# Kernel optimization log

Measured on AMD Instinct MI355X. Metric: run time of the kernel, lower is better.

The kernel has to match this reference:

```python
"""One layer of a Hymba-style hybrid decoder trunk with parallel head groups.

Per layer i:
  hn   = RMSNorm(h)
  proj = hn @ w_in[i]  -> columns split into [q | k | v | z | xBC | dt]
  head group A: causal sliding-window (128) grouped-query attention with rotary q/k
                and learned per-head attention sinks, computed in banded 128-blocks
  head group B: Mamba-2 SSD mixer (causal depthwise conv on xBC, grouped B/C,
                chunked scan, D skip, SiLU(z) gate + gated RMSNorm)
  h = h + concat([A, B]) @ w_o[i]
  h = h + ConvGLU(RMSNorm(h))   (up-proj -> causal depthwise conv width 3 -> SiLU gate -> down-proj)
  h = h + sigmoid(h @ Wg + bg) * (p[i] @ Wp)   (per-layer input embedding)
out = RMSNorm(h)

Inputs: x (BATCH, SEQ, D_MODEL) f32, p (DEPTH, BATCH, SEQ, PLE_DIM) f32,
positions (BATCH, SEQ) int32, per-layer parameters stacked over DEPTH.
Output: (BATCH, SEQ, D_MODEL).
"""
import math
import jax
import jax.numpy as jnp
from jax import lax

D_MODEL = 4096
BATCH = 1
SEQ = 16384
DEPTH = 1

PLE_DIM = 256
D_MIX = D_MODEL
D_ATTN = D_MIX // 2
D_SSM = D_MIX - D_ATTN
HEAD_DIM = 64
N_Q_HEADS = D_ATTN // HEAD_DIM
N_KV_HEADS = N_Q_HEADS // 8
Q_PER_KV = N_Q_HEADS // N_KV_HEADS
WINDOW = 128
ROPE_THETA = 10000.0
SSM_HEAD_DIM = 64
N_SSM_HEADS = D_SSM // SSM_HEAD_DIM
SSM_STATE = 128
SSM_GROUPS = 8
HEADS_PER_GROUP = N_SSM_HEADS // SSM_GROUPS
SSM_CONV = 4
CHUNK = 128
D_FF = ((8 * D_MODEL // 3 + 255) // 256) * 256
FFN_CONV = 3
EPS = 1e-6

Q_COLS = N_Q_HEADS * HEAD_DIM
KV_COLS = N_KV_HEADS * HEAD_DIM
XBC_COLS = D_SSM + 2 * SSM_GROUPS * SSM_STATE
D_IN_PROJ = Q_COLS + 2 * KV_COLS + D_SSM + XBC_COLS + N_SSM_HEADS
SPLITS = [Q_COLS, Q_COLS + KV_COLS, Q_COLS + 2 * KV_COLS, Q_COLS + 2 * KV_COLS + D_SSM,
          Q_COLS + 2 * KV_COLS + D_SSM + XBC_COLS]


def rms_norm(x, g):
    xf = x.astype(jnp.float32)
    y = xf * lax.rsqrt(jnp.mean(xf * xf, axis=-1, keepdims=True) + EPS)
    return (y * g.astype(jnp.float32)).astype(x.dtype)


def causal_dwconv(x, w, b):
    K = w.shape[0]
    S = x.shape[1]
    xp = jnp.pad(x, ((0, 0), (K - 1, 0), (0, 0)))
    w = w.astype(x.dtype)
    y = xp[:, 0:S] * w[0]
    for k in range(1, K):
        y = y + xp[:, k:k + S] * w[k]
    return y + b.astype(x.dtype)


def rope(x, positions):
    half = x.shape[-1] // 2
    inv_freq = ROPE_THETA ** (-jnp.arange(half, dtype=jnp.float32) / half)
    ang = positions.astype(jnp.float32)[..., None] * inv_freq
    cos = jnp.cos(ang)[:, :, None, :]
    sin = jnp.sin(ang)[:, :, None, :]
    xf = x.astype(jnp.float32)
    x1, x2 = xf[..., :half], xf[..., half:]
    return jnp.concatenate([x1 * cos - x2 * sin, x2 * cos + x1 * sin], axis=-1).astype(x.dtype)


def sliding_window_attention(q, k, v, sinks):
    B, S = q.shape[0], q.shape[1]
    nb = S // WINDOW
    qb = q.reshape(B, nb, WINDOW, N_KV_HEADS, Q_PER_KV, HEAD_DIM)

    def band(t):
        tp = jnp.pad(t, ((0, 0), (WINDOW, 0), (0, 0), (0, 0)))
        tp = tp.reshape(B, nb + 1, WINDOW, N_KV_HEADS, HEAD_DIM)
        return jnp.concatenate([tp[:, :-1], tp[:, 1:]], axis=2)

    kb, vb = band(k), band(v)
    scores = jnp.einsum('bnqkgd,bnskd->bnkgqs', qb, kb,
                        preferred_element_type=jnp.float32) * (HEAD_DIM ** -0.5)
    qi = jnp.arange(WINDOW)[:, None]
    si = jnp.arange(2 * WINDOW)[None, :]
    diff = qi + WINDOW - si
    in_band = (diff >= 0) & (diff < WINDOW)
    key_pos = (jnp.arange(nb)[:, None] - 1) * WINDOW + jnp.arange(2 * WINDOW)[None, :]
    valid = in_band[None] & (key_pos >= 0)[:, None, :]
    scores = jnp.where(valid[None, :, None, None], scores, -jnp.inf)
    sink = jnp.broadcast_to(
        sinks.astype(jnp.float32).reshape(1, 1, N_KV_HEADS, Q_PER_KV, 1, 1),
        scores.shape[:-1] + (1,))
    probs = jax.nn.softmax(jnp.concatenate([scores, sink], axis=-1), axis=-1)[..., :-1]
    out = jnp.einsum('bnkgqs,bnskd->bnqkgd', probs.astype(v.dtype), vb)
    return out.reshape(B, S, N_Q_HEADS * HEAD_DIM)


def ssd_mixer(z, xbc, dt, conv_w, conv_b, dt_bias, a_log, d_skip, norm_g):
    B, S = z.shape[0], z.shape[1]
    f32 = jnp.float32
    G, R, P, N, L = SSM_GROUPS, HEADS_PER_GROUP, SSM_HEAD_DIM, SSM_STATE, CHUNK
    nc = S // L
    xbc = jax.nn.silu(causal_dwconv(xbc, conv_w, conv_b)).astype(f32)
    xs = xbc[..., :D_SSM]
    bm = xbc[..., D_SSM:D_SSM + G * N]
    cm = xbc[..., D_SSM + G * N:]
    dt = jax.nn.softplus(dt.astype(f32) + dt_bias.astype(f32))
    a = -jnp.exp(a_log.astype(f32)).reshape(G, R)
    x = xs.reshape(B, nc, L, G, R, P)
    dtc = dt.reshape(B, nc, L, G, R)
    xdt = x * dtc[..., None]
    bmat = bm.reshape(B, nc, L, G, N)
    cmat = cm.reshape(B, nc, L, G, N)
    a_cs = jnp.cumsum(jnp.moveaxis(dtc * a, 2, -1), axis=-1)
    li = jnp.arange(L)
    causal = li[:, None] >= li[None, :]
    seg = a_cs[..., :, None] - a_cs[..., None, :]
    decay = jnp.exp(jnp.where(causal, seg, -jnp.inf))
    cb = jnp.einsum('bclgn,bcsgn->bcgls', cmat, bmat)
    w_intra = cb[:, :, :, None] * decay
    y_diag = jnp.einsum('bcgrls,bcsgrp->bclgrp', w_intra, xdt)
    decay_to_end = jnp.moveaxis(jnp.exp(a_cs[..., -1:] - a_cs), -1, 2)
    chunk_states = jnp.einsum('bclgn,bclgrp->bcgrpn', bmat, xdt * decay_to_end[..., None])
    chunk_decay = jnp.exp(a_cs[..., -1])

    def step(state, inp):
        s_c, d_c = inp
        return state * d_c[..., None, None] + s_c, state

    init = jnp.zeros((B, G, R, P, N), f32)
    _, prev = lax.scan(step, init, (jnp.moveaxis(chunk_states, 1, 0), jnp.moveaxis(chunk_decay, 1, 0)))
    prev = jnp.moveaxis(prev, 0, 1)
    decay_in = jnp.moveaxis(jnp.exp(a_cs), -1, 2)[..., None]
    y_off = jnp.einsum('bclgn,bcgrpn->bclgrp', cmat, prev) * decay_in
    y = y_diag + y_off + x * d_skip.astype(f32).reshape(G, R)[:, :, None]
    y = y.reshape(B, S, D_SSM) * jax.nn.silu(z.astype(f32))
    return rms_norm(y, norm_g).astype(z.dtype)


def conv_glu_ffn(h, w_up, conv_w, conv_b, w_down):
    u = causal_dwconv(h @ w_up, conv_w, conv_b)
    gate, up = u[..., :D_FF], u[..., D_FF:]
    return (jax.nn.silu(gate) * up) @ w_down


def setup_inputs(seed: int = 0) -> dict:
    key = jax.random.key(seed)
    ks = jax.random.split(key, 24)
    f32 = jnp.float32

    def nrm(k, shape, scale):
        return jax.random.normal(k, shape, f32) * scale

    x = nrm(ks[0], (BATCH, SEQ, D_MODEL), 1.0)
    p = nrm(ks[1], (DEPTH, BATCH, SEQ, PLE_DIM), 1.0)
    positions = jnp.broadcast_to(jnp.arange(SEQ, dtype=jnp.int32), (BATCH, SEQ))
    norm_mix_g = 1.0 + nrm(ks[2], (DEPTH, D_MODEL), 0.02)
    w_in = nrm(ks[3], (DEPTH, D_MODEL, D_IN_PROJ), D_MODEL ** -0.5)
    attn_sinks = nrm(ks[4], (DEPTH, N_Q_HEADS), 0.5)
    ssm_conv_w = nrm(ks[5], (DEPTH, SSM_CONV, XBC_COLS), SSM_CONV ** -0.5)
    ssm_conv_b = nrm(ks[6], (DEPTH, XBC_COLS), 0.02)
    dt0 = jnp.exp(jax.random.uniform(ks[7], (DEPTH, N_SSM_HEADS), f32,
                                     math.log(1e-3), math.log(1e-1)))
    ssm_dt_bias = dt0 + jnp.log(-jnp.expm1(-dt0))
    ssm_a_log = jnp.log(jax.random.uniform(ks[8], (DEPTH, N_SSM_HEADS), f32, 1.0, 16.0))
    ssm_d = 1.0 + nrm(ks[9], (DEPTH, N_SSM_HEADS), 0.1)
    ssm_norm_g = 1.0 + nrm(ks[10], (DEPTH, D_SSM), 0.02)
    w_o = nrm(ks[11], (DEPTH, D_MIX, D_MODEL), D_MIX ** -0.5)
    norm_ffn_g = 1.0 + nrm(ks[12], (DEPTH, D_MODEL), 0.02)
    w_up = nrm(ks[13], (DEPTH, D_MODEL, 2 * D_FF), D_MODEL ** -0.5)
    ffn_conv_w = nrm(ks[14], (DEPTH, FFN_CONV, 2 * D_FF), FFN_CONV ** -0.5)
    ffn_conv_b = nrm(ks[15], (DEPTH, 2 * D_FF), 0.02)
    w_down = nrm(ks[16], (DEPTH, D_FF, D_MODEL), D_FF ** -0.5)
    ple_gate_w = nrm(ks[17], (DEPTH, D_MODEL, D_MODEL), D_MODEL ** -0.5)
    ple_gate_b = nrm(ks[18], (DEPTH, D_MODEL), 0.01)
    ple_proj = nrm(ks[19], (DEPTH, PLE_DIM, D_MODEL), PLE_DIM ** -0.5)
    norm_final_g = 1.0 + nrm(ks[20], (D_MODEL,), 0.02)
    return {'x': x, 'p': p, 'positions': positions, 'norm_mix_g': norm_mix_g, 'w_in': w_in,
            'attn_sinks': attn_sinks, 'ssm_conv_w': ssm_conv_w, 'ssm_conv_b': ssm_conv_b,
            'ssm_dt_bias': ssm_dt_bias, 'ssm_a_log': ssm_a_log, 'ssm_d': ssm_d,
            'ssm_norm_g': ssm_norm_g, 'w_o': w_o, 'norm_ffn_g': norm_ffn_g, 'w_up': w_up,
            'ffn_conv_w': ffn_conv_w, 'ffn_conv_b': ffn_conv_b, 'w_down': w_down,
            'ple_gate_w': ple_gate_w, 'ple_gate_b': ple_gate_b, 'ple_proj': ple_proj,
            'norm_final_g': norm_final_g}


def reference(x, p, positions, norm_mix_g, w_in, attn_sinks, ssm_conv_w, ssm_conv_b,
              ssm_dt_bias, ssm_a_log, ssm_d, ssm_norm_g, w_o, norm_ffn_g, w_up,
              ffn_conv_w, ffn_conv_b, w_down, ple_gate_w, ple_gate_b, ple_proj,
              norm_final_g):
    B, S = x.shape[0], x.shape[1]
    h = x
    for i in range(DEPTH):
        hn = rms_norm(h, norm_mix_g[i])
        proj = hn @ w_in[i]
        q, k, v, z, xbc, dt = jnp.split(proj, SPLITS, axis=-1)
        q = rope(q.reshape(B, S, N_Q_HEADS, HEAD_DIM), positions)
        k = rope(k.reshape(B, S, N_KV_HEADS, HEAD_DIM), positions)
        v = v.reshape(B, S, N_KV_HEADS, HEAD_DIM)
        y_attn = sliding_window_attention(q, k, v, attn_sinks[i])
        y_ssm = ssd_mixer(z, xbc, dt, ssm_conv_w[i], ssm_conv_b[i], ssm_dt_bias[i],
                          ssm_a_log[i], ssm_d[i], ssm_norm_g[i])
        h = h + jnp.concatenate([y_attn, y_ssm], axis=-1) @ w_o[i]
        h = h + conv_glu_ffn(rms_norm(h, norm_ffn_g[i]), w_up[i], ffn_conv_w[i],
                             ffn_conv_b[i], w_down[i])
        gate = jax.nn.sigmoid((h @ ple_gate_w[i] + ple_gate_b[i]).astype(jnp.float32)).astype(h.dtype)
        h = h + gate * (p[i] @ ple_proj[i])
    return rms_norm(h, norm_final_g)
```

## Files before the change

kernel.hip:

```cpp
#include <hip/hip_runtime.h>
#include <cstdio>
#include <cstdint>
#include <cstring>
namespace pg8 {
#define PG8_LAS __attribute__((address_space(3)))
typedef unsigned short bf16_t;
typedef short bf16x8 __attribute__((ext_vector_type(8)));
typedef float f32x4 __attribute__((ext_vector_type(4)));
typedef unsigned u32x4 __attribute__((ext_vector_type(4)));
typedef int i32x4 __attribute__((ext_vector_type(4)));
constexpr int BM = 256, BK = 64, HALF = 128, HTB = HALF * BK * 2  , STAGE_BYTES = 8 * HTB, NXCD = 8, WGM = 8;

__host__ __device__ __forceinline__ int lds_byte(int r, int c) { const int st = (r >> 4) * 2 + (c >> 5), rr = r & 15, cc = c & 31, ob = rr * 64 + cc * 2; return st * 1024 + (ob ^ (((ob >> 9) & 1) << 5)); }
__host__ __device__ __forceinline__ void stage_rc(int b, int& R, int& C) { const int st = b / 1024, sb = b % 1024, swz = sb ^ (((sb >> 9) & 1) << 5); R = (st >> 1) * 16 + swz / 64; C = (st & 1) * 32 + (swz % 64) / 2; }
__host__ __device__ __forceinline__ int perm32(int rho) { const int n = rho >> 4, i = rho & 15; return 8 * (i >> 2) + 4 * n + (i & 3); }

struct Unit { int pm, pn; };
struct Gemm { const bf16_t* A; const bf16_t* Bt; int M, N, K; size_t a_tstep = 0; };

struct StaticOrder {
    int nM, nN, nwg, G, c;
    __host__ __device__ void init(int M, int N, int G_, int c_) { nM = M / BM; nN = N / BM; nwg = nM * nN; G = G_; c = c_; }
    __host__ __device__ bool next(int i, Unit& u) const {
        const long L = (long)i * G + c; if (L >= nwg) return false;
// ... 561 lines not shown
    LAS const unsigned char* bt = lds + SSD_BT; LAS const unsigned char* ct = lds + SSD_CT;
    LAS const float* dtl = (LAS const float*)(lds + SSD_DT) + r * 128; LAS const float* acs = (LAS const float*)(lds + SSD_ACS) + r * 128;
    const float Dh = dskip[hd];
    f32x16 acc[2][2];
#pragma unroll
    for (int i = 0; i < 2; ++i)
#pragma unroll
        for (int j = 0; j < 2; ++j)
#pragma unroll
            for (int e = 0; e < 16; ++e) acc[i][j][e] = 0.f;
    {
        bf16x8 P[2][8]; const bf16_t* pv = PREV + ((size_t)(c * 32 + hd) * 64) * 128;
#pragma unroll
        for (int pt = 0; pt < 2; ++pt)
#pragma unroll
            for (int ks = 0; ks < 8; ++ks) P[pt][ks] = *(const bf16x8*)(pv + (32 * pt + l31) * 128 + 16 * ks + 8 * h);
#pragma unroll
        for (int lt = 0; lt < 2; ++lt) { const int l0 = 32 * (lt ? 3 - lh : lh);
#pragma unroll
            for (int ks = 0; ks < 8; ++ks) { const bf16x8 Cf = lds_row8(ct, l0 + l31, 2 * ks + h);
#pragma unroll
                for (int pt = 0; pt < 2; ++pt) acc[lt][pt] = MFMA32(Cf, P[pt][ks], acc[lt][pt]); }
#pragma unroll
            for (int q4 = 0; q4 < 4; ++q4) { const f32x4 a = *(LAS const f32x4*)(acs + l0 + 8 * q4 + 4 * h);
#pragma unroll
                for (int e = 0; e < 4; ++e) { const float f = __expf(a[e]); acc[lt][0][4 * q4 + e] *= f; acc[lt][1][4 * q4 + e] *= f; } } }
    }
#pragma unroll
    for (int lt = 0; lt < 2; ++lt) {
        const int gl = lt ? 3 - lh : lh, l0 = 32 * gl, lrow = l0 + l31; const float acs_l = acs[lrow];
        for (int st = 0; st <= gl; ++st) { const int s0 = 32 * st;
            f32x16 X;
#pragma unroll
            for (int e = 0; e < 16; ++e) X[e] = 0.f;
#pragma unroll
            for (int ks = 0; ks < 8; ++ks) { const bf16x8 Bf = lds_row8(bt, s0 + l31, 2 * ks + h), Cf = lds_row8(ct, l0 + l31, 2 * ks + h); X = MFMA32(Bf, Cf, X); }
            float w[16];
#pragma unroll
            for (int q4 = 0; q4 < 4; ++q4) { const int sb = s0 + 8 * q4 + 4 * h; const f32x4 as = *(LAS const f32x4*)(acs + sb), ds = *(LAS const f32x4*)(dtl + sb);
#pragma unroll
                for (int e = 0; e < 4; ++e) { const int s = sb + e; float v = X[4 * q4 + e] * __expf(fminf(acs_l - as[e], 0.f)) * ds[e]; v = (s <= lrow) ? v : 0.f; v = (s == lrow) ? v + Dh : v; w[4 * q4 + e] = v; } }
#pragma unroll
            for (int kp = 0; kp < 2; ++kp) { u32x4 pk; pk.x = cvt_pk_bf16(w[8 * kp + 0], w[8 * kp + 1]); pk.y = cvt_pk_bf16(w[8 * kp + 2], w[8 * kp + 3]); pk.z = cvt_pk_bf16(w[8 * kp + 4], w[8 * kp + 5]); pk.w = cvt_pk_bf16(w[8 * kp + 6], w[8 * kp + 7]);
                const bf16x8 Wf = __builtin_bit_cast(bf16x8, pk); const int rowb = s0 + 16 * kp + 4 * h;
#pragma unroll
                for (int pt = 0; pt < 2; ++pt) { const bf16x8 Xf = cat4(lds_tr4(xt, rowb, xc + pt, lane), lds_tr4(xt, rowb + 8, xc + pt, lane)); acc[lt][pt] = MFMA32(Wf, Xf, acc[lt][pt]); } }
        }
    }
    __syncthreads();
    const int row = tid >> 2, qd = tid & 3; const size_t trow = (size_t)(c * 128 + row);
    {
        const bf16_t* zp = Z + trow * DSSM + g * 256 + qd * 64;
#pragma unroll
        for (int j = 0; j < 8; ++j) *(LAS u32x4*)(lds + row * 512 + qd * 128 + j * 16) = *(const u32x4*)(zp + j * 8);
    }
    __syncthreads();
#pragma unroll
    for (int lt = 0; lt < 2; ++lt)
#pragma unroll
        for (int pt = 0; pt < 2; ++pt)
#pragma unroll
            for (int i = 0; i < 16; ++i) { const int l = 32 * (lt ? 3 - lh : lh) + (i & 3) + 8 * (i >> 2) + 4 * h, col = 64 * r + 32 * pt + l31;
                LAS unsigned short* zp = (LAS unsigned short*)(lds + l * 512 + col * 2); const float zv = bf2f(*zp);
                *zp = (unsigned short)(cvt_pk_bf16(acc[lt][pt][i] * silu_f(zv), 0.f) & 0xffffu); }
    __syncthreads();
    {
        bf16_t* op = MIX + trow * DM + g * 256 + qd * 64; float ss = 0.f;
#pragma unroll
        for (int j = 0; j < 8; ++j) { const u32x4 v = *(LAS const u32x4*)(lds + row * 512 + qd * 128 + j * 16); float f[8]; unpack8(v, f);
#pragma unroll
            for (int e = 0; e < 8; ++e) ss += f[e] * f[e];
            *(u32x4*)(op + j * 8) = v; }
        ss += __shfl_xor(ss, 1); ss += __shfl_xor(ss, 2);
        if (qd == 0) unsafeAtomicAdd(rss + trow, ss);
    }
    __syncthreads();
}
constexpr int ATT_K = 0, ATT_V = 32768;
__device__ __forceinline__ unsigned off64(unsigned row, unsigned ch) { return 128u * row + 16u * (ch ^ (row & 7)); }
__device__ __forceinline__ s16x4 lds_tr4_64(LAS const unsigned char* tile, unsigned rowbase, unsigned c32, unsigned lane) {
    const unsigned blk = (lane >> 4) & 1, q = (lane & 15) >> 2, p = lane & 3;
    LAS const unsigned char* a = tile + off64(rowbase + q, 4 * c32 + 2 * blk + (p >> 1)) + 8 * (p & 1);
    return __builtin_bit_cast(s16x4, __builtin_amdgcn_ds_read_tr16_b64_v4i16((LAS s16x4*)a));
}
__device__ __forceinline__ void attn_unit(LAS unsigned char* lds, const bf16_t* Q, const bf16_t* Kb, const bf16_t* V, const float* sinks, bf16_t* MIX, int nb, int kv, int tid, int lane, int wave) {
    const int hq = kv * 8 + wave, h = lane >> 5, l31 = lane & 31;
    bf16x8 Qf[4];
#pragma unroll
    for (int ks = 0; ks < 4; ++ks) Qf[ks] = *(const bf16x8*)(Q + (size_t)(128 * nb + l31) * 2048 + hq * 64 + 16 * ks + 8 * h);
#pragma unroll
    for (int j = 0; j < 4; ++j) { const int idx = tid + 512 * j, row = idx >> 3, ch = idx & 7; int tok = 128 * (nb - 1) + row; tok = tok < 0 ? 0 : tok;
        const size_t go = (size_t)tok * 256 + kv * 64 + ch * 8;
        *(LAS u32x4*)(lds + ATT_K + off64(row, ch)) = *(const u32x4*)(Kb + go);
        *(LAS u32x4*)(lds + ATT_V + off64(row, ch)) = *(const u32x4*)(V + go); }
    __syncthreads();
    const float sink = sinks[hq];
    LAS const unsigned char* kt_ = lds + ATT_K; LAS const unsigned char* vt_ = lds + ATT_V;
    for (int sb = 0; sb < 4; ++sb) {
        const size_t qrow = (size_t)(128 * nb + 32 * sb + l31);
        f32x16 S[5];
#pragma unroll
        for (int rel = 0; rel < 5; ++rel) {
#pragma unroll
            for (int e = 0; e < 16; ++e) S[rel][e] = 0.f;
#pragma unroll
            for (int ks = 0; ks < 4; ++ks) { const bf16x8 Kf = *(LAS const bf16x8*)(kt_ + off64(32 * (sb + rel) + l31, 2 * ks + h)); S[rel] = MFMA32(Kf, Qf[ks], S[rel]); }
        }
        if (sb < 3) {
#pragma unroll
            for (int ks = 0; ks < 4; ++ks) Qf[ks] = *(const bf16x8*)(Q + (qrow + 32) * 2048 + hq * 64 + 16 * ks + 8 * h); }
        float m = -1e30f;
#pragma unroll
        for (int rel = 0; rel < 5; ++rel) { const bool tile_ok = (nb > 0) || (sb + rel >= 4);
#pragma unroll
            for (int i = 0; i < 16; ++i) { const int kr = (i & 3) + 8 * (i >> 2) + 4 * h; bool ok = tile_ok;
                if (rel == 0) ok = ok && (kr > l31);
                if (rel == 4) ok = ok && (kr <= l31);
                const float s = ok ? S[rel][i] * 0.125f : -1e30f; S[rel][i] = s; m = fmaxf(m, s); } }
        m = fmaxf(m, __shfl_xor(m, 32)); m = fmaxf(m, sink);
        float lsum = 0.f;
#pragma unroll
        for (int rel = 0; rel < 5; ++rel)
#pragma unroll
            for (int i = 0; i < 16; ++i) { const float p = __expf(S[rel][i] - m); S[rel][i] = p; lsum += p; }
        lsum += __shfl_xor(lsum, 32); lsum += __expf(sink - m);
        f32x16 O[2];
#pragma unroll
        for (int dt = 0; dt < 2; ++dt)
#pragma unroll
            for (int e = 0; e < 16; ++e) O[dt][e] = 0.f;
#pragma unroll
        for (int rel = 0; rel < 5; ++rel)
#pragma unroll
            for (int kp = 0; kp < 2; ++kp) { u32x4 pk; pk.x = cvt_pk_bf16(S[rel][8 * kp + 0], S[rel][8 * kp + 1]); pk.y = cvt_pk_bf16(S[rel][8 * kp + 2], S[rel][8 * kp + 3]);
                pk.z = cvt_pk_bf16(S[rel][8 * kp + 4], S[rel][8 * kp + 5]); pk.w = cvt_pk_bf16(S[rel][8 * kp + 6], S[rel][8 * kp + 7]);
                const bf16x8 Pf = __builtin_bit_cast(bf16x8, pk); const int rowb = 32 * (sb + rel) + 16 * kp + 4 * h;
#pragma unroll
                for (int dt = 0; dt < 2; ++dt) { const bf16x8 Vf = cat4(lds_tr4_64(vt_, rowb, dt, lane), lds_tr4_64(vt_, rowb + 8, dt, lane)); O[dt] = MFMA32(Vf, Pf, O[dt]); } }
        const float inv = 1.f / lsum;
        bf16_t* op = MIX + qrow * DM + 2048 + hq * 64;
#pragma unroll
        for (int dt = 0; dt < 2; ++dt)
#pragma unroll
            for (int i4 = 0; i4 < 4; ++i4) { f32x4 v; v[0] = O[dt][4 * i4] * inv; v[1] = O[dt][4 * i4 + 1] * inv; v[2] = O[dt][4 * i4 + 2] * inv; v[3] = O[dt][4 * i4 + 3] * inv;
                *(u32x2*)(op + 32 * dt + 8 * i4 + 4 * h) = pack4(v); }
    }
    __syncthreads();
}
typedef int i32x4 __attribute__((ext_vector_type(4)));
__device__ __forceinline__ f32x4 acc_i2f(const f32x4 a) { return __builtin_convertvector(__builtin_bit_cast(i32x4, a), f32x4); }
__device__ __forceinline__ u32x2 pack8_i8(const f32x4 a, const f32x4 b) {
    u32x2 w; w.x = (unsigned)((int)a[0] & 255) | ((unsigned)((int)a[1] & 255) << 8) | ((unsigned)((int)a[2] & 255) << 16) | ((unsigned)(int)a[3] << 24);
    w.y = (unsigned)((int)b[0] & 255) | ((unsigned)((int)b[1] & 255) << 8) | ((unsigned)((int)b[2] & 255) << 16) | ((unsigned)(int)b[3] << 24); return w; }
struct EpiInProj {
    static constexpr bool I8 = false, APERM = false, PERM = false, AFTER_DRAIN = false, HAS_MID = false; int tmid;
    bf16_t *Q, *Kb, *V, *Z, *XBC; float* DT; const float *rs0, *cosT, *sinT, *dt_bias;
    __device__ __forceinline__ void mid(f32x4 (&)[2][2][4][2], const pg8::Unit&, int, int) const {}
    __device__ __forceinline__ void operator()(const f32x4 (&acc)[2][2][4][2], const pg8::Unit& u, int wr, int wc, int fr, int fq) const {
        const int row0 = u.pm * 256 + wr * 64 + fr, pn = u.pn;
        if (pn < 9) {
            bf16_t* base = pn < 8 ? Q : Kb; const int ld = pn < 8 ? 2048 : 256, hb = pn < 8 ? pn * 4 : 0, dlo = 16 * (wc & 1) + 4 * fq;
#pragma unroll
            for (int ai = 0; ai < 2; ++ai) {
                float sv[4]; f32x4 cv[4], sn[4];
#pragma unroll
                for (int m = 0; m < 4; ++m) { const int row = row0 + ai * 128 + m * 16; sv[m] = rs0[row];
                    cv[m] = *(const f32x4*)(cosT + (size_t)row * 32 + dlo); sn[m] = *(const f32x4*)(sinT + (size_t)row * 32 + dlo); }
                asm volatile("" ::: "memory");
#pragma unroll
                for (int m = 0; m < 4; ++m) { const int row = row0 + ai * 128 + m * 16; const float s = sv[m]; const f32x4 c4 = cv[m], s4 = sn[m];
#pragma unroll
                    for (int bj = 0; bj < 2; ++bj) { const int hh = hb + 2 * bj + (wc >> 1); const f32x4 x1 = acc[ai][bj][m][0], x2 = acc[ai][bj][m][1];
                        const f32x4 o1 = (x1 * c4 - x2 * s4) * s, o2 = (x2 * c4 + x1 * s4) * s;
                        bf16_t* dst = base + (size_t)row * ld + hh * 64 + dlo;
                        *(u32x2*)dst = pack4(o1); *(u32x2*)(dst + 32) = pack4(o2); } }
                asm volatile("" ::: "memory"); }
        } else if (pn < 34) {
            bf16_t* base; int ld, col0;
            if (pn == 9) { base = V; ld = 256; col0 = 0; } else if (pn < 18) { base = Z; ld = 2048; col0 = (pn - 10) * 256; } else { base = XBC; ld = 4096; col0 = (pn - 18) * 256; }
            col0 += wc * 32 + 8 * fq;
            float sv[2][4];
#pragma unroll
            for (int ai = 0; ai < 2; ++ai)
#pragma unroll
                for (int m = 0; m < 4; ++m) sv[ai][m] = rs0[row0 + ai * 128 + m * 16];
            asm volatile("" ::: "memory");
#pragma unroll
            for (int ai = 0; ai < 2; ++ai)
#pragma unroll
                for (int m = 0; m < 4; ++m) { const int row = row0 + ai * 128 + m * 16; const float s = sv[ai][m];
#pragma unroll
                    for (int bj = 0; bj < 2; ++bj) *(u32x4*)(base + (size_t)row * ld + col0 + bj * 128) = pack8(acc[ai][bj][m][0] * s, acc[ai][bj][m][1] * s); }
        } else if (wc == 0) {
            const f32x4 b0 = *(const f32x4*)(dt_bias + 8 * fq), b1 = *(const f32x4*)(dt_bias + 8 * fq + 4);
            float sv[2][4];
#pragma unroll
            for (int ai = 0; ai < 2; ++ai)
#pragma unroll
                for (int m = 0; m < 4; ++m) sv[ai][m] = rs0[row0 + ai * 128 + m * 16];
            asm volatile("" ::: "memory");
#pragma unroll
            for (int ai = 0; ai < 2; ++ai)
#pragma unroll
                for (int m = 0; m < 4; ++m) { const int row = row0 + ai * 128 + m * 16; const float s = sv[ai][m];
                    f32x4 v0 = acc[ai][0][m][0] * s + b0, v1 = acc[ai][0][m][1] * s + b1;
#pragma unroll
                    for (int e = 0; e < 4; ++e) { v0[e] = softplus_f(v0[e]); v1[e] = softplus_f(v1[e]); }
                    *(f32x4*)(DT + (size_t)row * 32 + 8 * fq) = v0; *(f32x4*)(DT + (size_t)row * 32 + 8 * fq + 4) = v1; }
        }
    }
};
struct EpiWo {
    static constexpr bool I8 = false, APERM = false, PERM = false, AFTER_DRAIN = false, HAS_MID = true; int tmid;
    const float* x; bf16_t* HB; const float* rss_ssm; float* rss1; signed char* HQ; const float* rs0;
    __device__ __forceinline__ void mid(f32x4 (&acc)[2][2][4][2], const pg8::Unit& u, int wr, int fr) const {
#pragma unroll
        for (int ai = 0; ai < 2; ++ai)
#pragma unroll
            for (int m = 0; m < 4; ++m) { const int row = u.pm * 256 + wr * 64 + fr + ai * 128 + m * 16; const float sc = rsqrtf(rss_ssm[row] * (1.f / DSSM) + EPS);
#pragma unroll
                for (int bj = 0; bj < 2; ++bj)
#pragma unroll
                    for (int n = 0; n < 2; ++n) acc[ai][bj][m][n] *= sc; }
    }
    __device__ __forceinline__ void operator()(const f32x4 (&acc)[2][2][4][2], const pg8::Unit& u, int wr, int wc, int fr, int fq) const {
        const int row0 = u.pm * 256 + wr * 64 + fr, col0 = u.pn * 256 + wc * 32 + 8 * fq;
#pragma unroll
        for (int ai = 0; ai < 2; ++ai)
#pragma unroll
            for (int mp = 0; mp < 2; ++mp) {
                f32x4 xr[2][2][2]; float iqv[2];
#pragma unroll
                for (int mm = 0; mm < 2; ++mm) { const int row = row0 + ai * 128 + (2 * mp + mm) * 16; iqv[mm] = rs0[row];
#pragma unroll
                    for (int bj = 0; bj < 2; ++bj) { const size_t off = (size_t)row * DM + col0 + bj * 128; xr[mm][bj][0] = *(const f32x4*)(x + off); xr[mm][bj][1] = *(const f32x4*)(x + off + 4); } }
#pragma unroll
                for (int mm = 0; mm < 2; ++mm) { const int m = 2 * mp + mm, row = row0 + ai * 128 + m * 16; float ss = 0.f; const float iq = (127.f / QCLIP) * iqv[mm];
#pragma unroll
                    for (int bj = 0; bj < 2; ++bj) { const size_t off = (size_t)row * DM + col0 + bj * 128;
                        const f32x4 h0 = xr[mm][bj][0] + acc[ai][bj][m][0], h1 = xr[mm][bj][1] + acc[ai][bj][m][1];
                        *(u32x4*)(HB + off) = pack8(h0, h1);
                        { f32x4 q0, q1;
#pragma unroll
                          for (int ee = 0; ee < 4; ++ee) { q0[ee] = fminf(fmaxf(rintf(h0[ee] * iq), -127.f), 127.f); q1[ee] = fminf(fmaxf(rintf(h1[ee] * iq), -127.f), 127.f); }
                          *(u32x2*)(HQ + off) = pack8_i8(q0, q1); }
                        ss += (h0[0] * h0[0] + h0[1] * h0[1]) + (h0[2] * h0[2] + h0[3] * h0[3]) + (h1[0] * h1[0] + h1[1] * h1[1]) + (h1[2] * h1[2] + h1[3] * h1[3]); }
                    ss += __shfl_xor(ss, 16); ss += __shfl_xor(ss, 32);
                    if (fq == 0) unsafeAtomicAdd(rss1 + row, ss); }
                asm volatile("" ::: "memory"); }
    }
};
struct EpiUpPlain {
    static constexpr bool I8 = false, APERM = false, PERM = false, AFTER_DRAIN = false, HAS_MID = false; int tmid;
    bf16_t* U; const float* rss1;
    __device__ __forceinline__ void mid(f32x4 (&)[2][2][4][2], const pg8::Unit&, int, int) const {}
    __device__ __forceinline__ void operator()(const f32x4 (&acc)[2][2][4][2], const pg8::Unit& u, int wr, int wc, int fr, int fq) const {
        const int row0 = u.pm * 256 + wr * 64 + fr, col0 = u.pn * 256 + wc * 32 + 8 * fq;
#pragma unroll
        for (int ai = 0; ai < 2; ++ai)
#pragma unroll
            for (int m = 0; m < 4; ++m) { const int row = row0 + ai * 128 + m * 16; const float s = rsqrtf(rss1[row] * (1.f / DM) + EPS);
#pragma unroll
                for (int bj = 0; bj < 2; ++bj) *(u32x4*)(U + (size_t)row * DFF + col0 + bj * 128) = pack8(acc[ai][bj][m][0] * s, acc[ai][bj][m][1] * s); }
    }
};
struct EpiDown {
    static constexpr bool I8 = false, APERM = false, PERM = false, AFTER_DRAIN = false, HAS_MID = false; int tmid;
    bf16_t* HB; signed char* HQ; const float* rss1;
    __device__ __forceinline__ void mid(f32x4 (&)[2][2][4][2], const pg8::Unit&, int, int) const {}
    __device__ __forceinline__ void operator()(const f32x4 (&acc)[2][2][4][2], const pg8::Unit& u, int wr, int wc, int fr, int fq) const {
        const int row0 = u.pm * 256 + wr * 64 + fr, col0 = u.pn * 256 + wc * 32 + 8 * fq;
#pragma unroll
        for (int ai = 0; ai < 2; ++ai) {
            u32x4 hr[4][2]; float q1v[4];
#pragma unroll
            for (int m = 0; m < 4; ++m) { q1v[m] = rss1[row0 + ai * 128 + m * 16];
#pragma unroll
                for (int bj = 0; bj < 2; ++bj) hr[m][bj] = *(const u32x4*)(HB + (size_t)(row0 + ai * 128 + m * 16) * DM + col0 + bj * 128); }
#pragma unroll
            for (int m = 0; m < 4; ++m) { const float iq = (127.f / QCLIP) * rsqrtf(q1v[m] * (1.f / DM) + EPS);
#pragma unroll
                for (int bj = 0; bj < 2; ++bj) { float hv[8]; unpack8(hr[m][bj], hv); const size_t off = (size_t)(row0 + ai * 128 + m * 16) * DM + col0 + bj * 128;
                    f32x4 h0 = acc[ai][bj][m][0], h1 = acc[ai][bj][m][1];
#pragma unroll
                    for (int e = 0; e < 4; ++e) { h0[e] += hv[e]; h1[e] += hv[4 + e]; }
                    *(u32x4*)(HB + off) = pack8(h0, h1);
                    f32x4 q0, q1;
#pragma unroll
                    for (int ee = 0; ee < 4; ++ee) { q0[ee] = fminf(fmaxf(rintf(h0[ee] * iq), -127.f), 127.f); q1[ee] = fminf(fmaxf(rintf(h1[ee] * iq), -127.f), 127.f); }
                    *(u32x2*)(HQ + off) = pack8_i8(q0, q1); } }
            asm volatile("" ::: "memory"); }
    }
};
struct EpiBf {
    static constexpr bool I8 = false, APERM = false, PERM = false, AFTER_DRAIN = false, HAS_MID = false; int tmid;
    bf16_t* O; int ldo;
    __device__ __forceinline__ void mid(f32x4 (&)[2][2][4][2], const pg8::Unit&, int, int) const {}
    __device__ __forceinline__ void operator()(const f32x4 (&acc)[2][2][4][2], const pg8::Unit& u, int wr, int wc, int fr, int fq) const {
        const int row0 = u.pm * 256 + wr * 64 + fr, col0 = u.pn * 256 + wc * 32 + 8 * fq;
#pragma unroll
        for (int ai = 0; ai < 2; ++ai)
#pragma unroll
            for (int m = 0; m < 4; ++m) { const int row = row0 + ai * 128 + m * 16;
#pragma unroll
                for (int bj = 0; bj < 2; ++bj) *(u32x4*)(O + (size_t)row * ldo + col0 + bj * 128) = pack8(acc[ai][bj][m][0], acc[ai][bj][m][1]); }
    }
};
struct EpiGate {
    static constexpr bool I8 = true, APERM = false, PERM = false, AFTER_DRAIN = false, HAS_MID = false; int tmid;
    float* H; const bf16_t* HB; const bf16_t* PP; const float* bg; float* rss3; const float* rss1; const float* cmax;
    __device__ __forceinline__ void mid(f32x4 (&)[2][2][4][2], const pg8::Unit&, int, int) const {}
    __device__ __forceinline__ void operator()(const f32x4 (&acc)[2][2][4][2], const pg8::Unit& u, int wr, int wc, int fr, int fq) const {
        const int row0 = u.pm * 256 + wr * 64 + fr, col0 = u.pn * 256 + wc * 32 + 8 * fq;
        f32x4 bv[2][2], sb[2][2];
#pragma unroll
        for (int bj = 0; bj < 2; ++bj) { bv[bj][0] = *(const f32x4*)(bg + col0 + bj * 128); bv[bj][1] = *(const f32x4*)(bg + col0 + bj * 128 + 4);
            sb[bj][0] = *(const f32x4*)(cmax + col0 + bj * 128) * (1.f / 127.f); sb[bj][1] = *(const f32x4*)(cmax + col0 + bj * 128 + 4) * (1.f / 127.f); }
#pragma unroll
        for (int ai = 0; ai < 2; ++ai)
#pragma unroll
            for (int mp = 0; mp < 2; ++mp) {
                u32x4 hr[2][2], pr[2][2]; float q1v[2];
#pragma unroll
                for (int mm = 0; mm < 2; ++mm) { const int row = row0 + ai * 128 + (2 * mp + mm) * 16; q1v[mm] = rss1[row];
#pragma unroll
                    for (int bj = 0; bj < 2; ++bj) { const size_t off = (size_t)row * DM + col0 + bj * 128; hr[mm][bj] = *(const u32x4*)(HB + off); pr[mm][bj] = *(const u32x4*)(PP + off); } }
#pragma unroll
                for (int mm = 0; mm < 2; ++mm) { const int m = 2 * mp + mm, row = row0 + ai * 128 + m * 16; float ss = 0.f; const float sa = (QCLIP / 127.f) * sqrtf(q1v[mm] * (1.f / DM) + EPS);
#pragma unroll
                    for (int bj = 0; bj < 2; ++bj) { const size_t off = (size_t)row * DM + col0 + bj * 128;
                        float pv[8], hv[8]; unpack8(pr[mm][bj], pv); unpack8(hr[mm][bj], hv);
                        const f32x4 g0 = acc_i2f(acc[ai][bj][m][0]) * (sb[bj][0] * sa) + bv[bj][0], g1 = acc_i2f(acc[ai][bj][m][1]) * (sb[bj][1] * sa) + bv[bj][1]; f32x4 h0, h1;
#pragma unroll
                        for (int e = 0; e < 4; ++e) { h0[e] = hv[e] + pv[e] * sigm_f(g0[e]); h1[e] = hv[4 + e] + pv[4 + e] * sigm_f(g1[e]); }
                        *(f32x4*)(H + off) = h0; *(f32x4*)(H + off + 4) = h1;
                        ss += (h0[0] * h0[0] + h0[1] * h0[1]) + (h0[2] * h0[2] + h0[3] * h0[3]) + (h1[0] * h1[0] + h1[1] * h1[1]) + (h1[2] * h1[2] + h1[3] * h1[3]); }
                    ss += __shfl_xor(ss, 16); ss += __shfl_xor(ss, 32);
                    if (fq == 0) unsafeAtomicAdd(rss3 + row, ss); }
                asm volatile("" ::: "memory"); }
    }
};


__device__ __forceinline__ float dpp_shr1z(float src) { return __int_as_float(__builtin_amdgcn_update_dpp(0, __float_as_int(src), 0x111, 0xf, 0xf, true)); }
__device__ __forceinline__ f32x4 shr1z4(const f32x4 a) { f32x4 r; r[0] = dpp_shr1z(a[0]); r[1] = dpp_shr1z(a[1]); r[2] = dpp_shr1z(a[2]); r[3] = dpp_shr1z(a[3]); return r; }
struct EpiUpConv {
    static constexpr bool I8 = true, APERM = true, PERM = false, AFTER_DRAIN = false, HAS_MID = false; int tmid;
    bf16_t* ACT; const float* rss1; const float* cw; const float* cb; LAS float* X; const float* rs0; const float* cmax;
    __device__ __forceinline__ void mid(f32x4 (&)[2][2][4][2], const pg8::Unit&, int, int) const {}
    __device__ __forceinline__ void conv4(f32x4 (&y)[4], const f32x4 (&x)[4], LAS const float* wl) const {
        const f32x4 w0 = *(LAS const f32x4*)wl, w1 = *(LAS const f32x4*)(wl + 128), w2 = *(LAS const f32x4*)(wl + 256), b = *(LAS const f32x4*)(wl + 384);
        const f32x4 x1 = shr1z4(x[3]), x2 = shr1z4(x[2]);
        y[0] = b + w2 * x[0] + w1 * x1 + w0 * x2;
        y[1] = b + w2 * x[1] + w1 * x[0] + w0 * x1;
        y[2] = b + w2 * x[2] + w1 * x[1] + w0 * x[0];
        y[3] = b + w2 * x[3] + w1 * x[2] + w0 * x[1];
    }
    __device__ __forceinline__ void operator()(const f32x4 (&acc)[2][2][4][2], const pg8::Unit& u, int wr, int wc, int fr, int fq) const {
        const int T0 = 254 * u.pm - 2, colp = wc * 32 + 8 * fq, cbase = u.pn * 128 + colp;
        LAS float* WL = X + 2048;
        typedef float f32x2 __attribute__((ext_vector_type(2)));
        const int tid = (wr * 4 + wc) * 64 + fq * 16 + fr, q = tid >> 6, c2 = (tid & 63) * 2, gu = q >> 2, k = q & 3;
        const float* src = (k < 3 ? cw + (size_t)k * 2 * DFF : cb) + gu * DFF + u.pn * 128 + c2;
        f32x2 wv = *(const f32x2*)src;
        const f32x2 cm = *(const f32x2*)(cmax + gu * DFF + u.pn * 128 + c2);
        float qv[2][4], r0v[2][4];
#pragma unroll
        for (int ai = 0; ai < 2; ++ai)
#pragma unroll
            for (int m = 0; m < 4; ++m) { const int t = T0 + ai * 128 + wr * 64 + 4 * fr + m; const int tc = ((t >= 0) && (t < SEQ)) ? t : 0; qv[ai][m] = rss1[tc]; r0v[ai][m] = rs0[tc]; }
        asm volatile("" ::: "memory");
        if (k < 3) wv = wv * cm * (1.f / 127.f);
        *(LAS f32x2*)(WL + q * 128 + c2) = wv;
        float rs[2][4];
#pragma unroll
        for (int ai = 0; ai < 2; ++ai)
#pragma unroll
            for (int m = 0; m < 4; ++m) { const int t = T0 + ai * 128 + wr * 64 + 4 * fr + m; const bool ok = (t >= 0) && (t < SEQ);
                rs[ai][m] = ok ? rsqrtf(qv[ai][m] * (1.f / DM) + EPS) * (QCLIP / 127.f) * __builtin_amdgcn_rcpf(r0v[ai][m]) : 0.f; }
        if (fr == 15) {
#pragma unroll
            for (int ai = 0; ai < 2; ++ai)
#pragma unroll
                for (int bj = 0; bj < 2; ++bj)
#pragma unroll
                    for (int n = 0; n < 2; ++n) { *(LAS f32x4*)(X + ((2 * ai + wr) * 2 + 0) * 256 + bj * 128 + colp + 4 * n) = acc_i2f(acc[ai][bj][2][n]) * rs[ai][2];
                                                  *(LAS f32x4*)(X + ((2 * ai + wr) * 2 + 1) * 256 + bj * 128 + colp + 4 * n) = acc_i2f(acc[ai][bj][3][n]) * rs[ai][3]; }
        }
        asm volatile("s_waitcnt lgkmcnt(0)" ::: "memory"); __builtin_amdgcn_s_barrier(); asm volatile("" ::: "memory");
#pragma unroll
        for (int ai = 0; ai < 2; ++ai) {
            const int pb = 2 * ai + wr - 1;
#pragma unroll
            for (int n = 0; n < 2; ++n) {
                const int cl = colp + 4 * n, cch = cbase + 4 * n;
                asm volatile("" ::: "memory");
                f32x4 yg[4], yu[4];
                { f32x4 x[4];
#pragma unroll
                  for (int m = 0; m < 4; ++m) x[m] = acc_i2f(acc[ai][0][m][n]) * rs[ai][m];
                  conv4(yg, x, WL + cl); }
                asm volatile("" : "+v"(yg[0]), "+v"(yg[1]), "+v"(yg[2]), "+v"(yg[3]) :: "memory");
                { f32x4 x[4];
#pragma unroll
                  for (int m = 0; m < 4; ++m) x[m] = acc_i2f(acc[ai][1][m][n]) * rs[ai][m];
                  conv4(yu, x, WL + 512 + cl); }
                if (fr == 0 && pb >= 0) {
                    const f32x4 h1g = *(LAS const f32x4*)(X + (pb * 2 + 1) * 256 + cl), h2g = *(LAS const f32x4*)(X + (pb * 2) * 256 + cl);
                    const f32x4 h1u = *(LAS const f32x4*)(X + (pb * 2 + 1) * 256 + 128 + cl), h2u = *(LAS const f32x4*)(X + (pb * 2) * 256 + 128 + cl);
                    const f32x4 g0 = *(LAS const f32x4*)(WL + cl), g1 = *(LAS const f32x4*)(WL + 128 + cl), u0 = *(LAS const f32x4*)(WL + 512 + cl), u1 = *(LAS const f32x4*)(WL + 640 + cl);
                    yg[0] += g1 * h1g + g0 * h2g; yg[1] += g0 * h1g; yu[0] += u1 * h1u + u0 * h2u; yu[1] += u0 * h1u;
                }
#pragma unroll
                for (int m = 0; m < 4; ++m) { const int R = ai * 128 + wr * 64 + 4 * fr + m, t = T0 + R; f32x4 o;
#pragma unroll
                    for (int e = 0; e < 4; ++e) o[e] = silu_f(yg[m][e]) * yu[m][e];
                    if (R >= 2 && t < SEQ) *(u32x2*)(ACT + (size_t)t * DFF + cch) = pack4(o); }
            }
        }
    }
};
constexpr int LDS_BYTES = 147456;
constexpr int RING_BYTES = 131072, MISC_OFF = RING_BYTES + 320;
constexpr int N_PHASES = 10;
struct Args { const float* in[22]; float* out; unsigned char* ws; int ph_lo, ph_hi, li, pad; };
struct PpOrder {
    int c, G;
    __device__ __forceinline__ bool next(int i, pg8::Unit& u) const {
        int L;
        if (G == 256) { if (c < 192) { if (i >= 2) return false; L = c * 2 + i; } else { if (i >= 10) return false; L = 384 + (c - 192) * 10 + i; } }
        else { L = i * G + c; if (L >= 1024) return false; }
        u.pm = L >> 4; u.pn = L & 15; return true;
    }
    __device__ __forceinline__ void a_ready(const pg8::Unit&) const {}
    __device__ __forceinline__ void done(const pg8::Unit&) const {}
};
typedef const __attribute__((address_space(4))) Args* ArgsP;
__device__ __forceinline__ ArgsP fresh_args() { ArgsP p = (ArgsP)__builtin_amdgcn_kernarg_segment_ptr(); asm volatile("" : "+s"(p)); return p; }
__device__ __forceinline__ int fresh_tid() { int t = threadIdx.x; asm volatile("" : "+v"(t)); return t; }
#define PH_IDS() ArgsP ap = fresh_args(); unsigned char* ws = ap->ws; float* ctl = (float*)(ws + WS_CTL); const int tid = fresh_tid(), lane = tid & 63, wave = __builtin_amdgcn_readfirstlane(tid >> 6); \
    const int G = gridDim.x, c = blockIdx.x, gw = c * 8 + wave, NGW = G * 8; const size_t gt = (size_t)c * 512 + tid, NGT = (size_t)G * 512; \
    (void)ctl; (void)lane; (void)gw; (void)NGW; (void)gt; (void)NGT; (void)ws
__global__ void __launch_bounds__(512, 2) k_fwd(Args a_unused) {
    extern __shared__ __attribute__((aligned(16))) unsigned char lds_raw[];
    LAS unsigned char* lds = (LAS unsigned char*)lds_raw;
    int lo, hi;
    XcdBarrier bar;
    {   PH_IDS();
        volatile LAS unsigned* MISC = (volatile LAS unsigned*)(lds + MISC_OFF);
        for (int u = tid; u < (LDS_BYTES - RING_BYTES) / 4; u += 512) ((LAS unsigned*)(lds + RING_BYTES))[u] = 0u;
        __syncthreads();
        bar = xcd_barrier_post((unsigned*)ctl + CW_BAR + ap->li * XCD_BAR_WORDS, MISC + 8);
        lo = ap->ph_lo; hi = ap->ph_hi; }
#define IN(k) (lo <= (k) && (k) < hi)
#define SEAM(k) do { if (IN(k) && IN((k) + 1)) xcd_barrier(bar); } while (0)

    if (IN(0)) { PH_IDS();
        LAS unsigned* scr = (LAS unsigned*)(lds + wave * 16384);
        TrJob j; j.pad = 0; j.qmax = nullptr;
        j.W = ap->in[4]; j.WT = (bf16_t*)(ws + WS_WIN); j.kscale = ap->in[3]; j.K = DM; j.N = NPROJ; j.nrows = NPROJ_PAD; j.kind = 1; j.kxor = 0; j.kscale_n = DM; ph_transpose(j, scr, gw, NGW, lane);
        j.kscale = nullptr; j.K = DM; j.N = DM; j.nrows = DM; j.kind = 0; j.kxor = 0; j.kscale_n = 0;
        j.W = ap->in[20]; j.WT = (bf16_t*)(ws + WS_WP); j.K = PLE; ph_transpose(j, scr, gw, NGW, lane);
        ph_xprep(ap->in[0], (bf16_t*)(ws + WS_XB), (float*)(ws + WS_RS0), gw, NGW, lane);
        ph_pprep(ap->in[1], (bf16_t*)(ws + WS_PB), gt, NGT);
        ph_trig((const int*)ap->in[2], (float*)(ws + WS_COS), (float*)(ws + WS_SIN), gt, NGT);
    }
    SEAM(0);
    if (IN(1)) { PH_IDS();
        { pg8::Gemm g{(const bf16_t*)(ws + WS_XB), (const bf16_t*)(ws + WS_WIN), SEQ, NPROJ_PAD, DM}; pg8::StaticOrder S; S.init(SEQ, NPROJ_PAD, G, c);
          EpiInProj E{0, (bf16_t*)(ws + WS_Q), (bf16_t*)(ws + WS_K), (bf16_t*)(ws + WS_V), (bf16_t*)(ws + WS_Z), (bf16_t*)(ws + WS_XBC), (float*)(ws + WS_DT),
                      (const float*)(ws + WS_RS0), (const float*)(ws + WS_COS), (const float*)(ws + WS_SIN), ap->in[8]};
          pg8::gemm_phase<EpiInProj, pg8::StaticOrder, true, true>(lds, g, S, E); }
        { pg8::Gemm g{(const bf16_t*)(ws + WS_PB), (const bf16_t*)(ws + WS_WP), SEQ, DM, PLE}; PpOrder S{c, G};
          EpiBf E{0, (bf16_t*)(ws + WS_PP), DM};
          pg8::gemm_phase<EpiBf, PpOrder, true, true>(lds, g, S, E); }
    }
    SEAM(1);
    if (IN(2)) { PH_IDS();
        for (int u = c; u < 512; u += G) attn_unit(lds, (const bf16_t*)(ws + WS_Q), (const bf16_t*)(ws + WS_K), (const bf16_t*)(ws + WS_V), ap->in[5], (bf16_t*)(ws + WS_MIX), u >> 2, u & 3, tid, lane, wave);
        for (int u = c; u < 1024; u += G) { const int ch = u >> 3, g = u & 7;
            ssd_stage<false>(lds, (const bf16_t*)(ws + WS_XBC), ap->in[6], ap->in[7], (const float*)(ws + WS_DT), ap->in[9], ch, g, tid, lane, wave);
            ssd_pass1_unit(lds, (float*)(ws + WS_STATES), (float*)(ws + WS_CDEC), ch, g, lane, wave);
            __syncthreads(); }
    }
    if (IN(2)) { PH_IDS();
        ph_colmax(ap->in[14], ap->in[13], DM, 2 * DFF, (unsigned*)ctl + CW_CMAX_UP, gw, NGW, lane);
        ph_colmax(ap->in[18], nullptr, DM, DM, (unsigned*)ctl + CW_CMAX_G, gw, NGW, lane);
    }
    SEAM(2);
    if (IN(3)) { PH_IDS(); ssd_scan((const float*)(ws + WS_STATES), (const float*)(ws + WS_CDEC), (bf16_t*)(ws + WS_PREV), gt, NGT); }
    SEAM(3);
    if (IN(4)) {
        for (int s = 0; s < 3; ++s) {
            const bool copy_first = ((blockIdx.x >> 3) & 1) != 0;
            if (s == 1) { PH_IDS();
                for (int u = c; u < 1024; u += G) { const int ch = u >> 3, g = u & 7;
                    ssd_stage<true>(lds, (const bf16_t*)(ws + WS_XBC), ap->in[6], ap->in[7], (const float*)(ws + WS_DT), ap->in[9], ch, g, tid, lane, wave);
                    ssd_pass3_unit(lds, (const bf16_t*)(ws + WS_PREV), ap->in[10], (const bf16_t*)(ws + WS_Z), (bf16_t*)(ws + WS_MIX), ctl + CW_RSS_SSM, ch, g, tid, lane, wave); }
            } else if ((s == 0) == copy_first) { PH_IDS();
                LAS unsigned* scr = (LAS unsigned*)(lds + wave * 16384);
                TrJob j; j.pad = 0; j.qmax = nullptr;
                j.W = ap->in[12]; j.WT = (bf16_t*)(ws + WS_WO); j.kscale = ap->in[11]; j.K = DM; j.N = DM; j.nrows = DM; j.kind = 0; j.kxor = 2048; j.kscale_n = 2048; ph_transpose(j, scr, gw, NGW, lane);
                j.qmax = ctl + CW_CMAX_UP; j.W = ap->in[14]; j.WT = (bf16_t*)(ws + WS_WUP); j.kscale = ap->in[13]; j.K = DM; j.N = 2 * DFF; j.nrows = 2 * DFF; j.kind = 2; j.kxor = 0; j.kscale_n = DM; ph_transpose_q8(j, scr, gw, NGW, lane); j.qmax = nullptr;
                j.W = ap->in[17]; j.WT = (bf16_t*)(ws + WS_WDN); j.kscale = nullptr; j.K = DFF; j.N = DM; j.nrows = DM; j.kind = 0; j.kxor = 0; j.kscale_n = 0; ph_transpose(j, scr, gw, NGW, lane);
                j.qmax = ctl + CW_CMAX_G; j.W = ap->in[18]; j.WT = (bf16_t*)(ws + WS_WG); j.K = DM; ph_transpose_q8(j, scr, gw, NGW, lane); j.qmax = nullptr;
                __syncthreads();
            }
        }
    }
    SEAM(4);
    if (IN(5)) { PH_IDS();
        pg8::Gemm g{(const bf16_t*)(ws + WS_MIX), (const bf16_t*)(ws + WS_WO), SEQ, DM, DM}; pg8::StaticOrder S; S.init(SEQ, DM, G, c);
        EpiWo E{32, ap->in[0], (bf16_t*)(ws + WS_XB), ctl + CW_RSS_SSM, ctl + CW_RSS1, (signed char*)(ws + WS_H1Q), (const float*)(ws + WS_RS0)};
        pg8::gemm_phase<EpiWo, pg8::StaticOrder, true, true>(lds, g, S, E);
    }
    SEAM(5);
    if (IN(6)) { PH_IDS();
        pg8::Gemm g{(const bf16_t*)(ws + WS_H1Q - 2 * DM), (const bf16_t*)(ws + WS_WUP), 65 * 256, 2 * DFF, DM, (size_t)254 * DM};     pg8::StaticOrder S; S.init(65 * 256, 2 * DFF, G, c);
        EpiUpConv E{0, (bf16_t*)(ws + WS_ACT), ctl + CW_RSS1, ap->in[15], ap->in[16], (LAS float*)(lds + RING_BYTES + 1024), (const float*)(ws + WS_RS0), ctl + CW_CMAX_UP};
        pg8::gemm_phase<EpiUpConv, pg8::StaticOrder, true, true>(lds, g, S, E);
    }
    SEAM(6);
    if (IN(7)) { PH_IDS();
        pg8::Gemm g{(const bf16_t*)(ws + WS_ACT), (const bf16_t*)(ws + WS_WDN), SEQ, DM, DFF}; pg8::StaticOrder S; S.init(SEQ, DM, G, c);
        EpiDown E{0, (bf16_t*)(ws + WS_XB), (signed char*)(ws + WS_H2Q), ctl + CW_RSS1};
        pg8::gemm_phase<EpiDown, pg8::StaticOrder, true, true>(lds, g, S, E);
    }
    SEAM(7);
    if (IN(8)) { PH_IDS();
        pg8::Gemm g{(const bf16_t*)(ws + WS_H2Q), (const bf16_t*)(ws + WS_WG), SEQ, DM, DM}; pg8::StaticOrder S; S.init(SEQ, DM, G, c);
        EpiGate E{0, ap->out, (const bf16_t*)(ws + WS_XB), (const bf16_t*)(ws + WS_PP), ap->in[19], ctl + CW_RSS3, ctl + CW_RSS1, ctl + CW_CMAX_G};
        pg8::gemm_phase<EpiGate, pg8::StaticOrder, true, true>(lds, g, S, E);
    }
    SEAM(8);
    if (IN(9)) { PH_IDS(); ph_final_norm(ap->out, ctl + CW_RSS3, ap->in[21], gt, NGT); }
#undef IN
#undef SEAM
}

#ifndef MK_N_LAUNCHES
#define MK_N_LAUNCHES 1
#endif
extern "C" void kernel_launch(void* const* d_in, const int* in_sizes, int n_in, void* d_out, int out_size, void* d_ws, size_t ws_size, hipStream_t stream) {
    if (n_in != 22 || out_size != SEQ * DM || ws_size < WS_END) { fprintf(stderr, "kernel_launch: unexpected shapes (n_in %d out %d ws %zu)\n", n_in, out_size, ws_size); return; }
    unsigned char* ws = (unsigned char*)d_ws;
    static int grid = 0;
    if (grid == 0) {
        int dev = 0, cus = 0, per_cu = 0;
        (void)hipGetDevice(&dev); (void)hipDeviceGetAttribute(&cus, hipDeviceAttributeMultiprocessorCount, dev);
        (void)hipFuncSetAttribute((const void*)k_fwd, hipFuncAttributeMaxDynamicSharedMemorySize, LDS_BYTES);
        (void)hipOccupancyMaxActiveBlocksPerMultiprocessor(&per_cu, (const void*)k_fwd, 512, LDS_BYTES);
        if (per_cu < 1) fprintf(stderr, "kernel_launch: occupancy query says %d blocks per CU\n", per_cu);
        (void)hipGetLastError();
        grid = cus > 0 ? cus : 256;
    }
    (void)hipMemsetAsync(ws + WS_CTL, 0, CTL_ZERO_BYTES, stream);
    Args a; memset(&a, 0, sizeof(a)); for (int i = 0; i < 22; ++i) a.in[i] = (const float*)d_in[i]; a.out = (float*)d_out; a.ws = ws;
    if (MK_N_LAUNCHES == 1) { a.ph_lo = 0; a.ph_hi = N_PHASES; a.li = 0; hipLaunchKernelGGL(k_fwd, dim3(grid), dim3(512), LDS_BYTES, stream, a); }
    else for (int k = 0; k < N_PHASES; ++k) { a.ph_lo = k; a.ph_hi = k + 1; a.li = k; hipLaunchKernelGGL(k_fwd, dim3(grid), dim3(512), LDS_BYTES, stream, a); }
}
```

Before: 5.182 ms.

## Move weight transposes into scan phase and vectorize sigmoid epilogues

Moves the weight transpose/quantize jobs out of phase 4, where they alternated with SSD pass 3 across blocks, and into phase 3 alongside the short inter-chunk SSD scan, so phase 4 runs only pass 3. The goal is to fill idle time in the scan phase, since the scan uses a limited set of threads. Separately, the PLE-gate and ConvGLU epilogues now use a vectorized sigmoid built from hardware exp2 and reciprocal intrinsics, plus vector accumulation for the sum of squares. The risk is that phase 3 grows if the scan and transposes contend, and the approximate rcp/exp2 can shift numerics slightly.

```diff
diff --git a/kernel.hip b/kernel.hip
--- a/kernel.hip
+++ b/kernel.hip
@@ -737,6 +737,16 @@
 __device__ __forceinline__ u32x2 pack8_i8(const f32x4 a, const f32x4 b) {
     u32x2 w; w.x = (unsigned)((int)a[0] & 255) | ((unsigned)((int)a[1] & 255) << 8) | ((unsigned)((int)a[2] & 255) << 16) | ((unsigned)(int)a[3] << 24);
     w.y = (unsigned)((int)b[0] & 255) | ((unsigned)((int)b[1] & 255) << 8) | ((unsigned)((int)b[2] & 255) << 16) | ((unsigned)(int)b[3] << 24); return w; }
+__device__ __forceinline__ f32x4 sigm4(const f32x4 x) { const f32x4 t = x * -1.4426950408889634f; f32x4 ex;
+#pragma unroll
+    for (int i = 0; i < 4; ++i) ex[i] = __builtin_amdgcn_exp2f(t[i]);
+    const f32x4 d = ex + 1.f; f32x4 r;
+#pragma unroll
+    for (int i = 0; i < 4; ++i) r[i] = __builtin_amdgcn_rcpf(d[i]);
+    return r; }
+__device__ __forceinline__ void unpack8v(const u32x4 w, f32x4& lo, f32x4& hi) {
+    lo[0] = __uint_as_float(w.x << 16); lo[1] = __uint_as_float(w.x & 0xffff0000u); lo[2] = __uint_as_float(w.y << 16); lo[3] = __uint_as_float(w.y & 0xffff0000u);
+    hi[0] = __uint_as_float(w.z << 16); hi[1] = __uint_as_float(w.z & 0xffff0000u); hi[2] = __uint_as_float(w.w << 16); hi[3] = __uint_as_float(w.w & 0xffff0000u); }
 struct EpiInProj {
     static constexpr bool I8 = false, APERM = false, PERM = false, AFTER_DRAIN = false, HAS_MID = false; int tmid;
     bf16_t *Q, *Kb, *V, *Z, *XBC; float* DT; const float *rs0, *cosT, *sinT, *dt_bias;
@@ -911,15 +921,15 @@
 #pragma unroll
                     for (int bj = 0; bj < 2; ++bj) { const size_t off = (size_t)row * DM + col0 + bj * 128; hr[mm][bj] = *(const u32x4*)(HB + off); pr[mm][bj] = *(const u32x4*)(PP + off); } }
 #pragma unroll
-                for (int mm = 0; mm < 2; ++mm) { const int m = 2 * mp + mm, row = row0 + ai * 128 + m * 16; float ss = 0.f; const float sa = (QCLIP / 127.f) * sqrtf(q1v[mm] * (1.f / DM) + EPS);
+                for (int mm = 0; mm < 2; ++mm) { const int m = 2 * mp + mm, row = row0 + ai * 128 + m * 16; f32x4 ssv = {0.f, 0.f, 0.f, 0.f}; const float sa = (QCLIP / 127.f) * sqrtf(q1v[mm] * (1.f / DM) + EPS);
 #pragma unroll
                     for (int bj = 0; bj < 2; ++bj) { const size_t off = (size_t)row * DM + col0 + bj * 128;
-                        float pv[8], hv[8]; unpack8(pr[mm][bj], pv); unpack8(hr[mm][bj], hv);
-                        const f32x4 g0 = acc_i2f(acc[ai][bj][m][0]) * (sb[bj][0] * sa) + bv[bj][0], g1 = acc_i2f(acc[ai][bj][m][1]) * (sb[bj][1] * sa) + bv[bj][1]; f32x4 h0, h1;
-#pragma unroll
-                        for (int e = 0; e < 4; ++e) { h0[e] = hv[e] + pv[e] * sigm_f(g0[e]); h1[e] = hv[4 + e] + pv[4 + e] * sigm_f(g1[e]); }
+                        f32x4 p0, p1, x0, x1; unpack8v(pr[mm][bj], p0, p1); unpack8v(hr[mm][bj], x0, x1);
+                        const f32x4 g0 = acc_i2f(acc[ai][bj][m][0]) * (sb[bj][0] * sa) + bv[bj][0], g1 = acc_i2f(acc[ai][bj][m][1]) * (sb[bj][1] * sa) + bv[bj][1];
+                        const f32x4 h0 = x0 + p0 * sigm4(g0), h1 = x1 + p1 * sigm4(g1);
                         *(f32x4*)(H + off) = h0; *(f32x4*)(H + off + 4) = h1;
-                        ss += (h0[0] * h0[0] + h0[1] * h0[1]) + (h0[2] * h0[2] + h0[3] * h0[3]) + (h1[0] * h1[0] + h1[1] * h1[1]) + (h1[2] * h1[2] + h1[3] * h1[3]); }
+                        ssv = ssv + h0 * h0; ssv = ssv + h1 * h1; }
+                    float ss = (ssv[0] + ssv[1]) + (ssv[2] + ssv[3]);
                     ss += __shfl_xor(ss, 16); ss += __shfl_xor(ss, 32);
                     if (fq == 0) unsafeAtomicAdd(rss3 + row, ss); }
                 asm volatile("" ::: "memory"); }
@@ -997,10 +1007,8 @@
                     yg[0] += g1 * h1g + g0 * h2g; yg[1] += g0 * h1g; yu[0] += u1 * h1u + u0 * h2u; yu[1] += u0 * h1u;
                 }
 #pragma unroll
-                for (int m = 0; m < 4; ++m) { const int R = ai * 128 + wr * 64 + 4 * fr + m, t = T0 + R; f32x4 o;
-#pragma unroll
-                    for (int e = 0; e < 4; ++e) o[e] = silu_f(yg[m][e]) * yu[m][e];
-                    if (R >= 2 && t < SEQ) *(u32x2*)(ACT + (size_t)t * DFF + cch) = pack4(o); }
+                for (int m = 0; m < 4; ++m) { const int R = ai * 128 + wr * 64 + 4 * fr + m, t = T0 + R;
+                    if (R >= 2 && t < SEQ) { const f32x4 o = yg[m] * sigm4(yg[m]) * yu[m]; *(u32x2*)(ACT + (size_t)t * DFF + cch) = pack4(o); } }
             }
         }
     }
@@ -1073,25 +1081,19 @@
         ph_colmax(ap->in[18], nullptr, DM, DM, (unsigned*)ctl + CW_CMAX_G, gw, NGW, lane);
     }
     SEAM(2);
-    if (IN(3)) { PH_IDS(); ssd_scan((const float*)(ws + WS_STATES), (const float*)(ws + WS_CDEC), (bf16_t*)(ws + WS_PREV), gt, NGT); }
+    if (IN(3)) { PH_IDS(); ssd_scan((const float*)(ws + WS_STATES), (const float*)(ws + WS_CDEC), (bf16_t*)(ws + WS_PREV), gt, NGT);
+        LAS unsigned* scr = (LAS unsigned*)(lds + wave * 16384);
+        TrJob j; j.pad = 0; j.qmax = nullptr;
+        j.W = ap->in[12]; j.WT = (bf16_t*)(ws + WS_WO); j.kscale = ap->in[11]; j.K = DM; j.N = DM; j.nrows = DM; j.kind = 0; j.kxor = 2048; j.kscale_n = 2048; ph_transpose(j, scr, gw, NGW, lane);
+        j.qmax = ctl + CW_CMAX_UP; j.W = ap->in[14]; j.WT = (bf16_t*)(ws + WS_WUP); j.kscale = ap->in[13]; j.K = DM; j.N = 2 * DFF; j.nrows = 2 * DFF; j.kind = 2; j.kxor = 0; j.kscale_n = DM; ph_transpose_q8(j, scr, gw, NGW, lane); j.qmax = nullptr;
+        j.W = ap->in[17]; j.WT = (bf16_t*)(ws + WS_WDN); j.kscale = nullptr; j.K = DFF; j.N = DM; j.nrows = DM; j.kind = 0; j.kxor = 0; j.kscale_n = 0; ph_transpose(j, scr, gw, NGW, lane);
+        j.qmax = ctl + CW_CMAX_G; j.W = ap->in[18]; j.WT = (bf16_t*)(ws + WS_WG); j.K = DM; ph_transpose_q8(j, scr, gw, NGW, lane); j.qmax = nullptr;
+    }
     SEAM(3);
-    if (IN(4)) {
-        for (int s = 0; s < 3; ++s) {
-            const bool copy_first = ((blockIdx.x >> 3) & 1) != 0;
-            if (s == 1) { PH_IDS();
-                for (int u = c; u < 1024; u += G) { const int ch = u >> 3, g = u & 7;
-                    ssd_stage<true>(lds, (const bf16_t*)(ws + WS_XBC), ap->in[6], ap->in[7], (const float*)(ws + WS_DT), ap->in[9], ch, g, tid, lane, wave);
-                    ssd_pass3_unit(lds, (const bf16_t*)(ws + WS_PREV), ap->in[10], (const bf16_t*)(ws + WS_Z), (bf16_t*)(ws + WS_MIX), ctl + CW_RSS_SSM, ch, g, tid, lane, wave); }
-            } else if ((s == 0) == copy_first) { PH_IDS();
-                LAS unsigned* scr = (LAS unsigned*)(lds + wave * 16384);
-                TrJob j; j.pad = 0; j.qmax = nullptr;
-                j.W = ap->in[12]; j.WT = (bf16_t*)(ws + WS_WO); j.kscale = ap->in[11]; j.K = DM; j.N = DM; j.nrows = DM; j.kind = 0; j.kxor = 2048; j.kscale_n = 2048; ph_transpose(j, scr, gw, NGW, lane);
-                j.qmax = ctl + CW_CMAX_UP; j.W = ap->in[14]; j.WT = (bf16_t*)(ws + WS_WUP); j.kscale = ap->in[13]; j.K = DM; j.N = 2 * DFF; j.nrows = 2 * DFF; j.kind = 2; j.kxor = 0; j.kscale_n = DM; ph_transpose_q8(j, scr, gw, NGW, lane); j.qmax = nullptr;
-                j.W = ap->in[17]; j.WT = (bf16_t*)(ws + WS_WDN); j.kscale = nullptr; j.K = DFF; j.N = DM; j.nrows = DM; j.kind = 0; j.kxor = 0; j.kscale_n = 0; ph_transpose(j, scr, gw, NGW, lane);
-                j.qmax = ctl + CW_CMAX_G; j.W = ap->in[18]; j.WT = (bf16_t*)(ws + WS_WG); j.K = DM; ph_transpose_q8(j, scr, gw, NGW, lane); j.qmax = nullptr;
-                __syncthreads();
-            }
-        }
+    if (IN(4)) { PH_IDS();
+        for (int u = c; u < 1024; u += G) { const int ch = u >> 3, g = u & 7;
+            ssd_stage<true>(lds, (const bf16_t*)(ws + WS_XBC), ap->in[6], ap->in[7], (const float*)(ws + WS_DT), ap->in[9], ch, g, tid, lane, wave);
+            ssd_pass3_unit(lds, (const bf16_t*)(ws + WS_PREV), ap->in[10], (const bf16_t*)(ws + WS_Z), (bf16_t*)(ws + WS_MIX), ctl + CW_RSS_SSM, ch, g, tid, lane, wave); }
     }
     SEAM(4);
     if (IN(5)) { PH_IDS();
```

After: 5.141 ms, median of 2. About the same (-0.8%).
